# Kernel tuning notes

Hardware: AMD Instinct MI355X
Metric: run time of the kernel (lower is better)

The kernel has to match this reference:

```python
"""Two layers of a conditioned hybrid decoder trunk (Hymba-style parallel head groups).

Each layer (macaron, pre-RMSNorm, adaLN shift/scale/gate from the conditioning vector c):
  h = h + 1/2 * gate1 * SwiGLU_1(mod1(RMSNorm(h)))
  h = h + gate2 * W_out[ SGU_heads(P) || DilatedAttn_heads(P) ],  P = mod2(RMSNorm(h)) @ W_in
  h = h + 1/2 * gate3 * SwiGLU_2(mod3(RMSNorm(h)))
followed by one final RMSNorm.

Mixer A: chunked causal spatial gating unit (gMLP): u * (tril(W_s) v + b) inside 128-position chunks, 4 heads of 128 channels.
Mixer B: causal LongNet mixture of dilated sliding-window attentions, 8 heads of 64 with rotary; each head runs the
(window, dilation) patterns (128,1), (512,4), (2048,16) on residue-class subsequences (keys gathered by stride) and the
branch outputs are combined weighted by their softmax denominators.

Inputs: x (BATCH, SEQ, D_MODEL), c (BATCH, D_MODEL), per-layer stacked weights. Output: (BATCH, SEQ, D_MODEL).
"""
import math
import jax, jax.numpy as jnp
from jax import lax

D_MODEL = 1024
BATCH = 8
SEQ = 4096
DEPTH = 2

MIX_WIDTH = D_MODEL
SGU_WIDTH = MIX_WIDTH // 2
SGU_HEADS = 4
SGU_HEAD_DIM = SGU_WIDTH // SGU_HEADS
CHUNK = 128
ATT_WIDTH = MIX_WIDTH - SGU_WIDTH
ATT_HEADS = 8
ATT_HEAD_DIM = ATT_WIDTH // ATT_HEADS
DILATED_PATTERNS = ((128, 1), (512, 4), (2048, 16))
ATT_BLOCK = 128
ROPE_THETA = 10000.0
D_FF = 2816
IN_WIDTH = 2 * SGU_WIDTH + 3 * ATT_WIDTH
N_ADA = 9
EPS = 1e-6


def rmsnorm(x, g):
    xf = x.astype(jnp.float32)
    y = xf * lax.rsqrt(jnp.mean(xf * xf, axis=-1, keepdims=True) + EPS)
    return (y * g.astype(jnp.float32)).astype(x.dtype)


def modulate(h, shift, scale):
    return h * (1.0 + scale[:, None, :]) + shift[:, None, :]


def swiglu(y, w_gate, w_up, w_down):
    return (jax.nn.silu(y @ w_gate) * (y @ w_up)) @ w_down


def rope_tables(S, dh, dtype):
    inv = ROPE_THETA ** (-jnp.arange(0, dh, 2, dtype=jnp.float32) / dh)
    ang = jnp.arange(S, dtype=jnp.float32)[:, None] * inv[None, :]
    ang = jnp.concatenate([ang, ang], axis=-1)
    return jnp.cos(ang)[:, None, :].astype(dtype), jnp.sin(ang)[:, None, :].astype(dtype)


def apply_rope(t, cos, sin):
    half = t.shape[-1] // 2
    rot = jnp.concatenate([-t[..., half:], t[..., :half]], axis=-1)
    return t * cos + rot * sin


def spatial_gating(u, v, ln_g, ln_b, w_s, b_s):
    """Chunked causal gMLP spatial gating. u, v: (B,S,H,dh); w_s: (H,CHUNK,CHUNK); b_s: (H,CHUNK)."""
    B, S, H, dh = u.shape
    u = jax.nn.gelu(u)
    v = jax.nn.gelu(v)
    vf = v.astype(jnp.float32)
    mu = jnp.mean(vf, axis=-1, keepdims=True)
    var = jnp.mean(jnp.square(vf - mu), axis=-1, keepdims=True)
    vn = ((vf - mu) * lax.rsqrt(var + EPS)).astype(v.dtype) * ln_g + ln_b
    vc = vn.reshape(B, S // CHUNK, CHUNK, H, dh)
    causal = jnp.tril(jnp.ones((CHUNK, CHUNK), dtype=bool))
    ws = jnp.where(causal[None], w_s, jnp.zeros_like(w_s))
    z = jnp.einsum('hij,bnjhc->bnihc', ws, vc) + b_s.T[None, None, :, :, None]
    return u * z.reshape(B, S, H, dh)


def dilated_branch(q, k, v, window, dil):
    """Causal dilated sliding-window attention: query t attends t - i*dil, i = 0..window//dil.
    q,k,v: (B,S,H,dh). Returns output (B,S,H,dh) f32 and log-sum-exp (B,S,H) f32."""
    B, S, H, dh = q.shape
    n_back = window // dil
    span = dil * ATT_BLOCK
    S_pad = -(-S // span) * span
    L = S_pad // dil
    nb = L // ATT_BLOCK

    def to_blocks(t):
        t = jnp.pad(t, ((0, 0), (0, S_pad - S), (0, 0), (0, 0)))
        t = t.reshape(B, L, dil, H, dh).transpose(0, 2, 3, 1, 4)
        return t.reshape(B, dil, H, nb, ATT_BLOCK, dh)

    def with_prev(t):
        prev = jnp.concatenate([jnp.zeros_like(t[:, :, :, :1]), t[:, :, :, :-1]], axis=3)
        return jnp.concatenate([prev, t], axis=4)

    qb = to_blocks(q)
    kk = with_prev(to_blocks(k))
    vv = with_prev(to_blocks(v))
    s = jnp.einsum('brhnqd,brhnkd->brhnqk', qb, kk,
                   preferred_element_type=jnp.float32) * (1.0 / math.sqrt(dh))
    qi = jnp.arange(ATT_BLOCK)[:, None]
    ki = jnp.arange(2 * ATT_BLOCK)[None, :]
    diff = qi + ATT_BLOCK - ki
    band = (diff >= 0) & (diff <= n_back)
    valid = (jnp.arange(nb)[:, None, None] > 0) | (ki[None] >= ATT_BLOCK)
    mask = band[None] & valid
    s = jnp.where(mask, s, -jnp.inf)
    m = jnp.max(s, axis=-1, keepdims=True)
    p = jnp.exp(s - m)
    den = jnp.sum(p, axis=-1, keepdims=True)
    o = jnp.einsum('brhnqk,brhnkd->brhnqd', p, vv.astype(jnp.float32)) / den
    lse = (m + jnp.log(den))[..., 0]
    o = o.reshape(B, dil, H, L, dh).transpose(0, 3, 1, 2, 4).reshape(B, S_pad, H, dh)[:, :S]
    lse = lse.reshape(B, dil, H, L).transpose(0, 3, 1, 2).reshape(B, S_pad, H)[:, :S]
    return o, lse


def dilated_mixture(q, k, v):
    outs, lses = [], []
    for window, dil in DILATED_PATTERNS:
        o, lse = dilated_branch(q, k, v, window, dil)
        outs.append(o)
        lses.append(lse)
    w = jax.nn.softmax(jnp.stack(lses, axis=0), axis=0)
    o = jnp.sum(w[..., None] * jnp.stack(outs, axis=0), axis=0)
    return o.astype(q.dtype)


def setup_inputs(seed: int = 0) -> dict:
    key = jax.random.key(seed)
    ks = jax.random.split(key, 20)
    f32 = jnp.float32
    nrm = lambda k, shape, scale: jax.random.normal(k, shape, f32) * scale
    return {
        "x": nrm(ks[0], (BATCH, SEQ, D_MODEL), 1.0),
        "c": nrm(ks[1], (BATCH, D_MODEL), 1.0),
        "ada_w": nrm(ks[2], (DEPTH, D_MODEL, N_ADA * D_MODEL), D_MODEL ** -0.5),
        "ada_b": nrm(ks[3], (DEPTH, N_ADA * D_MODEL), 0.02),
        "norm_g": 1.0 + nrm(ks[4], (DEPTH, 3, D_MODEL), 0.02),
        "ffn1_wg": nrm(ks[5], (DEPTH, D_MODEL, D_FF), D_MODEL ** -0.5),
        "ffn1_wu": nrm(ks[6], (DEPTH, D_MODEL, D_FF), D_MODEL ** -0.5),
        "ffn1_wd": nrm(ks[7], (DEPTH, D_FF, D_MODEL), D_FF ** -0.5),
        "ffn2_wg": nrm(ks[8], (DEPTH, D_MODEL, D_FF), D_MODEL ** -0.5),
        "ffn2_wu": nrm(ks[9], (DEPTH, D_MODEL, D_FF), D_MODEL ** -0.5),
        "ffn2_wd": nrm(ks[10], (DEPTH, D_FF, D_MODEL), D_FF ** -0.5),
        "w_in": nrm(ks[11], (DEPTH, D_MODEL, IN_WIDTH), D_MODEL ** -0.5),
        "sgu_ln_g": 1.0 + nrm(ks[12], (DEPTH, SGU_HEADS, SGU_HEAD_DIM), 0.02),
        "sgu_ln_b": nrm(ks[13], (DEPTH, SGU_HEADS, SGU_HEAD_DIM), 0.02),
        "sgu_w": nrm(ks[14], (DEPTH, SGU_HEADS, CHUNK, CHUNK), CHUNK ** -0.5),
        "sgu_b": 1.0 + nrm(ks[15], (DEPTH, SGU_HEADS, CHUNK), 0.02),
        "w_out": nrm(ks[16], (DEPTH, MIX_WIDTH, D_MODEL), MIX_WIDTH ** -0.5),
        "final_g": 1.0 + nrm(ks[17], (D_MODEL,), 0.02),
    }


def reference(x, c, ada_w, ada_b, norm_g, ffn1_wg, ffn1_wu, ffn1_wd, ffn2_wg, ffn2_wu, ffn2_wd,
              w_in, sgu_ln_g, sgu_ln_b, sgu_w, sgu_b, w_out, final_g):
    B, S, D = x.shape
    cos, sin = rope_tables(S, ATT_HEAD_DIM, x.dtype)
    c_act = jax.nn.silu(c)
    h = x
    for l in range(DEPTH):
        mod = c_act @ ada_w[l] + ada_b[l]
        sh1, sc1, g1, sh2, sc2, g2, sh3, sc3, g3 = jnp.split(mod, N_ADA, axis=-1)

        y = modulate(rmsnorm(h, norm_g[l, 0]), sh1, sc1)
        h = h + 0.5 * g1[:, None, :] * swiglu(y, ffn1_wg[l], ffn1_wu[l], ffn1_wd[l])

        y = modulate(rmsnorm(h, norm_g[l, 1]), sh2, sc2)
        proj = y @ w_in[l]
        u_a, v_a, q_b, k_b, v_b = jnp.split(
            proj, [SGU_WIDTH, 2 * SGU_WIDTH, 2 * SGU_WIDTH + ATT_WIDTH, 2 * SGU_WIDTH + 2 * ATT_WIDTH], axis=-1)
        u_a = u_a.reshape(B, S, SGU_HEADS, SGU_HEAD_DIM)
        v_a = v_a.reshape(B, S, SGU_HEADS, SGU_HEAD_DIM)
        out_a = spatial_gating(u_a, v_a, sgu_ln_g[l], sgu_ln_b[l], sgu_w[l], sgu_b[l])
        q_b = apply_rope(q_b.reshape(B, S, ATT_HEADS, ATT_HEAD_DIM), cos, sin)
        k_b = apply_rope(k_b.reshape(B, S, ATT_HEADS, ATT_HEAD_DIM), cos, sin)
        v_b = v_b.reshape(B, S, ATT_HEADS, ATT_HEAD_DIM)
        out_b = dilated_mixture(q_b, k_b, v_b)
        mixed = jnp.concatenate([out_a.reshape(B, S, SGU_WIDTH), out_b.reshape(B, S, ATT_WIDTH)], axis=-1)
        h = h + g2[:, None, :] * (mixed @ w_out[l])

        y = modulate(rmsnorm(h, norm_g[l, 2]), sh3, sc3)
        h = h + 0.5 * g3[:, None, :] * swiglu(y, ffn2_wg[l], ffn2_wu[l], ffn2_wd[l])
    return rmsnorm(h, final_g)
```

## Files before the change

### kernel.hip

```cpp
#include <hip/hip_runtime.h>
#include <hip/hip_cooperative_groups.h>
#include <cstdio>
namespace cg = cooperative_groups;

#define LAS __attribute__((address_space(3)))
#define DI __device__ __forceinline__
typedef unsigned short bf16_t;
typedef short bf16x8 __attribute__((ext_vector_type(8)));
typedef short s16x4 __attribute__((ext_vector_type(4)));
typedef float f32x4 __attribute__((ext_vector_type(4)));
typedef float f32x2 __attribute__((ext_vector_type(2)));
typedef float f32x16 __attribute__((ext_vector_type(16)));
typedef unsigned u32x4 __attribute__((ext_vector_type(4)));
typedef unsigned u32x2 __attribute__((ext_vector_type(2)));

constexpr int DM = 1024, NB = 8, SEQ = 4096, MTOK = NB * SEQ, FF = 2816, INW = 2560, NADA = 9;
constexpr int NTHR = 512;
constexpr float EPS = 1e-6f;

constexpr size_t SZ_UP = (size_t)2 * FF * DM * 2;
constexpr size_t SZ_DN = (size_t)DM * FF * 2;
constexpr size_t SZ_IN = (size_t)INW * DM * 2;
constexpr size_t SZ_OUT = (size_t)DM * DM * 2;
constexpr size_t WS_UP = 0;
constexpr size_t WS_DN = WS_UP + 4 * SZ_UP;
constexpr size_t WS_IN = WS_DN + 4 * SZ_DN;
constexpr size_t WS_OUT = WS_IN + 2 * SZ_IN;
constexpr size_t WS_SGUW = WS_OUT + 2 * SZ_OUT;
constexpr size_t WS_MOD = WS_SGUW + (size_t)2 * 4 * 128 * 128 * 2;
constexpr size_t WS_ROPE = WS_MOD + (size_t)2 * 8 * 9216 * 4;
constexpr size_t WS_Y = WS_ROPE + (size_t)4096 * 32 * 8;
constexpr size_t WS_PG = WS_Y + (size_t)MTOK * DM * 2;
constexpr size_t WS_MIX = WS_PG + (size_t)MTOK * FF * 2;
constexpr size_t WS_BUP = WS_MIX + (size_t)MTOK * DM * 2;
constexpr size_t WS_BIN = WS_BUP + (size_t)4 * 8 * 2 * FF * 4;
constexpr size_t WS_BAR = WS_BIN + (size_t)2 * 8 * INW * 4;
constexpr size_t WS_SSQ = WS_BAR + 16384;
constexpr size_t ZERO_BYTES = 16384 + (size_t)7 * MTOK * 4;
constexpr size_t WS_END = WS_BAR + ZERO_BYTES;

struct Params {
    const float *x, *c, *ada_w, *ada_b, *norm_g, *f1g, *f1u, *f1d, *f2g, *f2u, *f2d, *w_in, *sgu_ln_g, *sgu_ln_b, *sgu_w, *sgu_b, *w_out, *final_g;
    float* out; unsigned char* ws;
};

DI int launder_v(int x) { asm volatile("" : "+v"(x)); return x; }
template <class T> DI T* launder_p(T* q) { size_t z = 0; asm volatile("" : "+s"(z)); return (T*)((unsigned char*)q + z); }
DI float bf2f(unsigned short v) { return __uint_as_float((unsigned)v << 16); }
DI unsigned short f2bf(float f) { unsigned u = __float_as_uint(f); u += 0x7fffu + ((u >> 16) & 1u); return (unsigned short)(u >> 16); }
DI unsigned cvt_pk_bf16(float lo, float hi) { unsigned r; asm("v_cvt_pk_bf16_f32 %0, %1, %2" : "=v"(r) : "v"(lo), "v"(hi)); return r; }
DI float fast_exp2(float x) { return __builtin_amdgcn_exp2f(x); }
DI float fast_rcp(float x) { return __builtin_amdgcn_rcpf(x); }
DI float silu_f(float x) { return x * fast_rcp(1.0f + fast_exp2(-1.4426950409f * x)); }
DI float gelu_tanh_f(float x) { const float t = 0.7978845608f * (x + 0.044715f * x * x * x); return x * fast_rcp(1.0f + fast_exp2(-2.8853900818f * t)); }

namespace pg8 {
constexpr int BM = 256, BK = 64, HALF = 128, HTB = HALF * BK * 2, STAGE_BYTES = 8 * HTB, NXCD = 8, WGM = 8;
DI int lds_byte(int r, int c) { const int st = (r >> 4) * 2 + (c >> 5), rr = r & 15, cc = c & 31, ob = rr * 64 + cc * 2; return st * 1024 + (ob ^ (((ob >> 9) & 1) << 5)); }
DI void stage_rc(int b, int& R, int& C) { const int st = b / 1024, sb = b % 1024, swz = sb ^ (((sb >> 9) & 1) << 5); R = (st >> 1) * 16 + swz / 64; C = (st & 1) * 32 + (swz % 64) / 2; }
DI int perm32(int rho) { const int n = rho >> 4, i = rho & 15; return 8 * (i >> 2) + 4 * n + (i & 3); }
struct Unit { int pm, pn; };
struct Gemm { const bf16_t* A; const bf16_t* Bt; int M, N, K; };
struct StaticOrder {
    int nM, nN, nwg, G, c;
    DI void init(int M, int N, int G_, int c_) { nM = M / BM; nN = N / BM; nwg = nM * nN; G = G_; c = c_; }
    DI bool next(int i, Unit& u) const {
        const long L = (long)i * G + c; if (L >= nwg) return false;
        int wgid = (int)L; { const int q = nwg / NXCD, r = nwg % NXCD, xcd = wgid % NXCD, off = wgid / NXCD; wgid = (xcd < r ? xcd * (q + 1) : r * (q + 1) + (xcd - r) * q) + off; }
        const int nig = WGM * nN, gid = wgid / nig, fm = gid * WGM, gsz = (nM - fm) < WGM ? (nM - fm) : WGM;
        u.pm = fm + ((wgid % nig) % gsz); u.pn = (wgid % nig) / gsz; return true;
    }
};

template <class Epi>
DI void gemm_phase(LAS unsigned char* lds, const Gemm g, const StaticOrder& S, const Epi& E) {
    const int tid = launder_v(threadIdx.x), wid = __builtin_amdgcn_readfirstlane(tid >> 6), lane = tid & 63, wr = wid >> 2, wc = wid & 3, fr = lane & 15, fq = lane >> 4;
    const int K = g.K, nt = K / BK;
    unsigned voffA[2], voffB[2];
#pragma unroll
    for (int i = 0; i < 2; ++i) { int R, C; stage_rc(tid * 16 + i * 8192, R, C); const int Rb = Epi::PERM ? ((R & ~31) + perm32(R & 31)) : R;
        voffA[i] = (unsigned)(R * K + C) * 2u; voffB[i] = (unsigned)(Rb * K + C) * 2u; }
    const size_t kstep = (size_t)(BK * 2);
    const size_t hstep = (size_t)HALF * K * 2;
    const size_t tstep = 2 * hstep;
    const unsigned ldsw = (unsigned)wid * 1024u;
    const int aoff = lds_byte(wr * 64 + fr, fq * 8), boff = lds_byte(wc * 32 + fr, fq * 8);
#define PG8_SA(b, h) (((b) * 2 + (h)) * HTB)
// ... 54 lines not shown
        E(acc, cur, wr, wc, fr, fq);
        if (!has_next) break;
#pragma unroll
        for (int a = 0; a < 2; ++a)
#pragma unroll
            for (int b = 0; b < 2; ++b)
#pragma unroll
                for (int m = 0; m < 4; ++m)
#pragma unroll
                    for (int n = 0; n < 2; ++n) acc[a][b][m][n] = (f32x4){0.f, 0.f, 0.f, 0.f};
        cur = nxt; cA = nA; cB = nB; ++ui;
    }
    PG8_WAIT_V(0);
    if (wr == 0) PG8_BAR;
    PG8_BAR;
#undef PG8_SA
#undef PG8_SB
#undef PG8_STAGE
#undef PG8_LDA
#undef PG8_LDB
#undef PG8_MMA
#undef PG8_WAIT_V
#undef PG8_WAIT_L
#undef PG8_BAR
#undef PG8_SCHED
}
}

struct EpiSwiglu {
    static constexpr bool PERM = true;
    bf16_t* G; const float* ssq; const float* bias;
    DI void operator()(const f32x4 (&acc)[2][2][4][2], const pg8::Unit& u, int wr, int wc, int fr, int fq) const {
        const int row0 = u.pm * 256 + wr * 64 + fr, col0 = u.pn * 128 + wc * 32 + 8 * fq, b = (u.pm * 256) / SEQ;
        const float* bp = bias + (size_t)b * (2 * FF) + u.pn * 256 + wc * 32 + 8 * fq;
        const f32x4 bg0 = *(const f32x4*)bp, bg1 = *(const f32x4*)(bp + 4), bu0 = *(const f32x4*)(bp + 128), bu1 = *(const f32x4*)(bp + 132);
        float sq[8];
#pragma unroll
        for (int i = 0; i < 8; ++i) sq[i] = ssq[row0 + (i >> 2) * 128 + (i & 3) * 16];
#pragma unroll
        for (int ai = 0; ai < 2; ++ai)
#pragma unroll
            for (int m = 0; m < 4; ++m) {
                bf16_t* rowp = G + (size_t)(row0 + ai * 128 + m * 16) * FF + col0;
                const float rstd = rsqrtf(sq[ai * 4 + m] * (1.0f / DM) + EPS);
                const f32x4 g0 = acc[ai][0][m][0] * rstd + bg0, g1 = acc[ai][0][m][1] * rstd + bg1, u0 = acc[ai][1][m][0] * rstd + bu0, u1 = acc[ai][1][m][1] * rstd + bu1;
                u32x4 w;
                w.x = cvt_pk_bf16(silu_f(g0[0]) * u0[0], silu_f(g0[1]) * u0[1]); w.y = cvt_pk_bf16(silu_f(g0[2]) * u0[2], silu_f(g0[3]) * u0[3]);
                w.z = cvt_pk_bf16(silu_f(g1[0]) * u1[0], silu_f(g1[1]) * u1[1]); w.w = cvt_pk_bf16(silu_f(g1[2]) * u1[2], silu_f(g1[3]) * u1[3]);
                *(u32x4*)rowp = w;
            }
    }
};
struct EpiResid {
    static constexpr bool PERM = false;
    const float* hin; float* hout; const float* gate;
    bf16_t* ynext; float* ssqn; const float* gnext; const float* scnext;
    float gscale, pad_;
    DI void operator()(const f32x4 (&acc)[2][2][4][2], const pg8::Unit& u, int wr, int wc, int fr, int fq) const {
        const int row0 = u.pm * 256 + wr * 64 + fr, col0 = u.pn * 256 + wc * 32 + 4 * fq, b = (u.pm * 256) / SEQ;
        const bool has_y = ynext != nullptr;
        f32x4 gv[2][2], gm[2][2];
#pragma unroll
        for (int bj = 0; bj < 2; ++bj)
#pragma unroll
            for (int n = 0; n < 2; ++n) {
                gv[bj][n] = *(const f32x4*)(gate + (size_t)b * (NADA * DM) + col0 + bj * 128 + n * 16) * gscale;
                gm[bj][n] = *(const f32x4*)(gnext + col0 + bj * 128 + n * 16) * (*(const f32x4*)(scnext + (size_t)b * (NADA * DM) + col0 + bj * 128 + n * 16) + 1.0f);
            }
        f32x4 hv[2][2];
        { const size_t off = (size_t)row0 * DM + col0;
#pragma unroll
          for (int bj = 0; bj < 2; ++bj)
#pragma unroll
              for (int n = 0; n < 2; ++n) hv[bj][n] = *(const f32x4*)(hin + off + bj * 128 + n * 16); }
#pragma unroll
        for (int it = 0; it < 8; ++it) {
            const int ai = it >> 2, m = it & 3;
            const size_t off = (size_t)(row0 + ai * 128 + m * 16) * DM + col0;
            f32x4 hn2[2][2];
            if (it < 7) { const size_t off2 = (size_t)(row0 + ((it + 1) >> 2) * 128 + ((it + 1) & 3) * 16) * DM + col0;
#pragma unroll
                for (int bj = 0; bj < 2; ++bj)
#pragma unroll
                    for (int n = 0; n < 2; ++n) hn2[bj][n] = *(const f32x4*)(hin + off2 + bj * 128 + n * 16); }
            __builtin_amdgcn_sched_barrier(0);
            float rs = 0.f;
#pragma unroll
            for (int bj = 0; bj < 2; ++bj)
#pragma unroll
                for (int n = 0; n < 2; ++n) {
                    const f32x4 hn = hv[bj][n] + gv[bj][n] * acc[ai][bj][m][n];
                    *(f32x4*)(hout + off + bj * 128 + n * 16) = hn;
                    rs += hn[0] * hn[0] + hn[1] * hn[1] + hn[2] * hn[2] + hn[3] * hn[3];
                    if (has_y) { const f32x4 a = hn * gm[bj][n]; u32x2 w; w.x = cvt_pk_bf16(a[0], a[1]); w.y = cvt_pk_bf16(a[2], a[3]); *(u32x2*)(ynext + off + bj * 128 + n * 16) = w; }
                }
            rs += __shfl_xor(rs, 16); rs += __shfl_xor(rs, 32);
            if (fq == 0) (void)__hip_atomic_fetch_add(ssqn + row0 + ai * 128 + m * 16, rs, __ATOMIC_RELAXED, __HIP_MEMORY_SCOPE_AGENT);
            if (it < 7) {
#pragma unroll
                for (int bj = 0; bj < 2; ++bj)
#pragma unroll
                    for (int n = 0; n < 2; ++n) hv[bj][n] = hn2[bj][n]; }
        }
    }
};
struct EpiIn {
    static constexpr bool PERM = true;
    bf16_t* P; const float* rope; const float* ssq; const float* bias;
    DI void operator()(const f32x4 (&acc)[2][2][4][2], const pg8::Unit& u, int wr, int wc, int fr, int fq) const {
        const int row0 = u.pm * 256 + wr * 64 + fr, col0 = u.pn * 256 + wc * 32 + 8 * fq, kind = u.pn >> 1, b = (u.pm * 256) / SEQ;
        const int i0 = 16 * (wc & 1) + 4 * fq;
        const bool is_rope = (kind == 2 || kind == 3);
        const float* bp = bias + (size_t)b * INW + col0;
        const f32x4 bv00 = *(const f32x4*)bp, bv01 = *(const f32x4*)(bp + 4), bv10 = *(const f32x4*)(bp + 128), bv11 = *(const f32x4*)(bp + 132);
        float sq[8];
#pragma unroll
        for (int i = 0; i < 8; ++i) sq[i] = ssq[row0 + (i >> 2) * 128 + (i & 3) * 16];
        const float qs = (kind == 2) ? 0.125f * 1.4426950409f : 1.0f;
        f32x4 cs0 = {1.f, 0.f, 1.f, 0.f}, cs1 = {1.f, 0.f, 1.f, 0.f};
        if (is_rope) { const f32x4* rp = (const f32x4*)(rope + ((size_t)(row0 & (SEQ - 1)) * 32 + i0) * 2); cs0 = rp[0]; cs1 = rp[1]; }
#pragma unroll
        for (int it = 0; it < 8; ++it) {
            const int ai = it >> 2, m = it & 3;
            const int row = row0 + ai * 128 + m * 16;
            bf16_t* rowp = P + (size_t)row * INW + col0;
            const float rstd = rsqrtf(sq[it] * (1.0f / DM) + EPS);
            f32x4 cn0 = cs0, cn1 = cs1;
            if (is_rope && it < 7) { const int row2 = row0 + ((it + 1) >> 2) * 128 + ((it + 1) & 3) * 16;
                const f32x4* rp = (const f32x4*)(rope + ((size_t)(row2 & (SEQ - 1)) * 32 + i0) * 2); cn0 = rp[0]; cn1 = rp[1]; }
            __builtin_amdgcn_sched_barrier(0);
#pragma unroll
            for (int bj = 0; bj < 2; ++bj) {
                f32x4 v0 = acc[ai][bj][m][0] * rstd + (bj ? bv10 : bv00), v1 = acc[ai][bj][m][1] * rstd + (bj ? bv11 : bv01);
                if (kind <= 1) {
#pragma unroll
                    for (int j = 0; j < 4; ++j) { v0[j] = gelu_tanh_f(v0[j]); v1[j] = gelu_tanh_f(v1[j]); }
                } else if (kind <= 3) {
#pragma unroll
                    for (int j = 0; j < 4; ++j) { const float cj = (j < 2 ? cs0 : cs1)[(j & 1) * 2], sj = (j < 2 ? cs0 : cs1)[(j & 1) * 2 + 1];
                        const float x1 = v0[j], x2 = v1[j]; v0[j] = (x1 * cj - x2 * sj) * qs; v1[j] = (x2 * cj + x1 * sj) * qs; }
                }
                u32x4 w; w.x = cvt_pk_bf16(v0[0], v0[1]); w.y = cvt_pk_bf16(v0[2], v0[3]); w.z = cvt_pk_bf16(v1[0], v1[1]); w.w = cvt_pk_bf16(v1[2], v1[3]);
                *(u32x4*)(rowp + bj * 128) = w;
            }
            cs0 = cn0; cs1 = cn1;
        }
    }
};

DI void tr_tile(const float* src, int ld_src, int srccol0, int k0, bf16_t* dst, int ld_dst, int n0, bool rperm, LAS float* tile, int tid) {
#pragma unroll
    for (int i = 0; i < 2; ++i) {
        const int idx = tid + i * NTHR, row = idx >> 4, c4 = idx & 15;
        const f32x4 v = *(const f32x4*)(src + (size_t)(k0 + row) * ld_src + srccol0 + c4 * 4);
        LAS float* t = tile + row * 65 + c4 * 4; t[0] = v[0]; t[1] = v[1]; t[2] = v[2]; t[3] = v[3];
// ... 27 lines not shown
#pragma unroll
            for (int b = 0; b < 8; ++b) { a[b][0] = 0.f; a[b][1] = 0.f; }
            const float* w = p.ada_w + (size_t)l * DM * (NADA * DM) + (size_t)(kg * 64) * (NADA * DM) + cb * 64 + cp * 2;
#pragma unroll 4
            for (int k = 0; k < 64; ++k) {
                const f32x2 wv = *(const f32x2*)(w + (size_t)k * (NADA * DM));
#pragma unroll
                for (int b = 0; b < 8; ++b) { const float sv = s[b * DM + kg * 64 + k]; a[b][0] += sv * wv.x; a[b][1] += sv * wv.y; }
            }
#pragma unroll
            for (int b = 0; b < 8; ++b) { red[(kg * 8 + b) * 64 + cp * 2] = a[b][0]; red[(kg * 8 + b) * 64 + cp * 2 + 1] = a[b][1]; }
            __syncthreads();
            { const int b = tid >> 6, col = tid & 63; float sum = 0.f;
#pragma unroll
              for (int g = 0; g < 16; ++g) sum += red[(g * 8 + b) * 64 + col];
              const int n = cb * 64 + col;
              ((float*)(ws + WS_MOD))[((size_t)l * 8 + b) * (NADA * DM) + n] = sum + p.ada_b[(size_t)l * (NADA * DM) + n]; }
            __syncthreads();
        } else if (it < IT_MOD + IT_ROPE) {
            const int idx = (it - IT_MOD) * NTHR + tid, pos = idx >> 5, i = idx & 31;
            const float inv = exp2f(-(float)i * (13.287712379549449f / 32.0f));
            const float ang = (float)pos * inv;
            const double rev = (double)ang * 0.15915494309189535;
            const float fr = (float)(rev - floor(rev));
            f32x2 cs; cs.x = __builtin_amdgcn_cosf(fr); cs.y = __builtin_amdgcn_sinf(fr);
            ((f32x2*)(ws + WS_ROPE))[idx] = cs;
        } else if (it < IT_UP0) {
            const int idx = (it - IT_MOD - IT_ROPE) * NTHR + tid, j = idx & 127, i = (idx >> 7) & 127;
            ((bf16_t*)(ws + WS_SGUW))[idx] = (j <= i) ? f2bf(p.sgu_w[idx]) : (bf16_t)0;
        } else if (it < IT_DN0) {
            const int r = it - IT_UP0, lf = r / T_UP, t = r % T_UP, nb = t >> 4, kb = t & 15, l = lf >> 1, f = lf & 1;
            const int n0 = nb * 64, tl = n0 >> 8, half = (n0 >> 7) & 1, j0 = n0 & 127;
            const float* src = (f ? (half ? p.f2u : p.f2g) : (half ? p.f1u : p.f1g)) + (size_t)l * DM * FF;
            tr_tile(src, FF, tl * 128 + j0, kb * 64, (bf16_t*)(ws + WS_UP + (size_t)lf * SZ_UP), DM, n0, false, (LAS float*)lds, tid);
        } else if (it < IT_IN0) {
            const int r = it - IT_DN0, lf = r / T_DN, t = r % T_DN, nb = t / 44, kb = t % 44, l = lf >> 1, f = lf & 1;
            const float* src = (f ? p.f2d : p.f1d) + (size_t)l * FF * DM;
            tr_tile(src, DM, nb * 64, kb * 64, (bf16_t*)(ws + WS_DN + (size_t)lf * SZ_DN), FF, nb * 64, false, (LAS float*)lds, tid);
        } else if (it < IT_OUT0) {
            const int r = it - IT_IN0, l = r / T_IN, t = r % T_IN, nb = t >> 4, kb = t & 15, n0 = nb * 64;
            tr_tile(p.w_in + (size_t)l * DM * INW, INW, n0, kb * 64, (bf16_t*)(ws + WS_IN + (size_t)l * SZ_IN), DM, n0, (n0 >= 1024 && n0 < 2048), (LAS float*)lds, tid);
        } else {
            const int r = it - IT_OUT0, l = r / T_OUT, t = r % T_OUT, nb = t >> 4, kb = t & 15;
            tr_tile(p.w_out + (size_t)l * DM * DM, DM, nb * 64, kb * 64, (bf16_t*)(ws + WS_OUT + (size_t)l * SZ_OUT), DM, nb * 64, false, (LAS float*)lds, tid);
        }
    }
}

DI float wave_sum(float v) {
#pragma unroll
    for (int o = 32; o >= 1; o >>= 1) v += __shfl_xor(v, o);
    return v;
}
DI void norm0_phase(const float* h, const float* g, const float* sc, bf16_t* y, float* ssq, int tid) {
    tid = launder_v(tid);
    const int wave = tid >> 6, lane = tid & 63;
    for (int row = blockIdx.x * 8 + wave; row < MTOK; row += gridDim.x * 8) {
        const int b = row / SEQ;
        const float* hp = h + (size_t)row * DM;
        f32x4 v[4]; float ss = 0.f;
#pragma unroll
        for (int i = 0; i < 4; ++i) { v[i] = *(const f32x4*)(hp + i * 256 + lane * 4); ss += v[i][0] * v[i][0] + v[i][1] * v[i][1] + v[i][2] * v[i][2] + v[i][3] * v[i][3]; }
        ss = wave_sum(ss);
        if (lane == 0) ssq[row] = ss;
#pragma unroll
        for (int i = 0; i < 4; ++i) {
            const int col = i * 256 + lane * 4;
            const f32x4 gv = *(const f32x4*)(g + col), sv = *(const f32x4*)(sc + (size_t)b * (NADA * DM) + col);
            const f32x4 o = v[i] * gv * (sv + 1.0f);
            u32x2 w; w.x = cvt_pk_bf16(o[0], o[1]); w.y = cvt_pk_bf16(o[2], o[3]);
            *(u32x2*)(y + (size_t)row * DM + col) = w;
        }
    }
}
DI void bias_phase(unsigned char* ws, int tid) {
    tid = launder_v(tid);
    const int wave = tid >> 6, lane = tid & 63;
    const float* mod = (const float*)(ws + WS_MOD);
    for (int ri = blockIdx.x * 8 + wave; ri < 4 * 2 * FF + 2 * INW; ri += gridDim.x * 8) {
        const bf16_t* bt; const float* sh; float* outp; int bstride;
        if (ri < 4 * 2 * FF) { const int lf = ri / (2 * FF), n = ri % (2 * FF), l = lf >> 1, sb = (lf & 1) * 2;
            bt = (const bf16_t*)(ws + WS_UP + (size_t)lf * SZ_UP) + (size_t)n * DM; sh = mod + (size_t)l * 8 * (NADA * DM) + (3 * sb) * DM;
            outp = (float*)(ws + WS_BUP) + (size_t)lf * 8 * (2 * FF) + n; bstride = 2 * FF;
        } else { const int r2 = ri - 4 * 2 * FF, l = r2 / INW, n = r2 % INW;
            bt = (const bf16_t*)(ws + WS_IN + (size_t)l * SZ_IN) + (size_t)n * DM; sh = mod + (size_t)l * 8 * (NADA * DM) + 3 * DM;
            outp = (float*)(ws + WS_BIN) + (size_t)l * 8 * INW + n; bstride = INW; }
        float w[16];
#pragma unroll
        for (int i = 0; i < 2; ++i) { const u32x4 q = *(const u32x4*)(bt + lane * 16 + 8 * i);
#pragma unroll
            for (int k = 0; k < 4; ++k) { w[8 * i + 2 * k] = __uint_as_float(q[k] << 16); w[8 * i + 2 * k + 1] = __uint_as_float(q[k] & 0xffff0000u); } }
        float res = 0.f;
#pragma unroll
        for (int b = 0; b < 8; ++b) {
            float d = 0.f;
#pragma unroll
            for (int i = 0; i < 4; ++i) { const f32x4 sv = *(const f32x4*)(sh + (size_t)b * (NADA * DM) + lane * 16 + 4 * i); d += sv[0] * w[4 * i] + sv[1] * w[4 * i + 1] + sv[2] * w[4 * i + 2] + sv[3] * w[4 * i + 3]; }
            d = wave_sum(d);
            res = (lane == b) ? d : res;
        }
        if (lane < 8) outp[(size_t)lane * bstride] = res;
    }
}
DI void final_norm_phase(float* h, const float* g, const float* ssq, int tid) {
    const int wave = tid >> 6, lane = tid & 63;
    for (int row = blockIdx.x * 8 + wave; row < MTOK; row += gridDim.x * 8) {
        float* hp = h + (size_t)row * DM;
        const float rstd = rsqrtf(ssq[row] * (1.0f / DM) + EPS);
#pragma unroll
        for (int i = 0; i < 4; ++i) { const int col = i * 256 + lane * 4; const f32x4 gv = *(const f32x4*)(g + col); *(f32x4*)(hp + col) = *(const f32x4*)(hp + col) * rstd * gv; }
    }
}

#define MFMA32(a, b, c) __builtin_amdgcn_mfma_f32_32x32x16_bf16((a), (b), (c), 0, 0, 0)
DI bf16x8 pack8(const f32x16& x, int s) {
    u32x4 p; p.x = cvt_pk_bf16(x[8 * s], x[8 * s + 1]); p.y = cvt_pk_bf16(x[8 * s + 2], x[8 * s + 3]); p.z = cvt_pk_bf16(x[8 * s + 4], x[8 * s + 5]); p.w = cvt_pk_bf16(x[8 * s + 6], x[8 * s + 7]);
    return __builtin_bit_cast(bf16x8, p);
}

DI void sgu_item(const Params& p, int l, int item, LAS unsigned char* lds, int tid) {
    tid = launder_v(tid); unsigned char* wsl = launder_p(p.ws);
    const bf16_t* P = (const bf16_t*)(wsl + WS_PG); bf16_t* mixed = (bf16_t*)(wsl + WS_MIX);
    const int b = item >> 7, rem = item & 127, chunk = rem >> 2, hh = rem & 3;
    const size_t T0 = (size_t)b * SEQ + chunk * 128;
    {
        const int j = tid >> 2, qd = tid & 3;
        const bf16_t* vp = P + (T0 + j) * INW + 512 + 128 * hh + 32 * qd;
        float v[32];
#pragma unroll
        for (int i = 0; i < 4; ++i) { const u32x4 w = *(const u32x4*)(vp + 8 * i);
#pragma unroll
            for (int k = 0; k < 4; ++k) { v[8 * i + 2 * k] = __uint_as_float(w[k] << 16); v[8 * i + 2 * k + 1] = __uint_as_float(w[k] & 0xffff0000u); } }
        float sum = 0.f;
#pragma unroll
        for (int i = 0; i < 32; ++i) sum += v[i];
        sum += __shfl_xor(sum, 1); sum += __shfl_xor(sum, 2);
        const float mu = sum * (1.0f / 128.0f);
        float sq = 0.f;
#pragma unroll
        for (int i = 0; i < 32; ++i) { const float d = v[i] - mu; sq += d * d; }
        sq += __shfl_xor(sq, 1); sq += __shfl_xor(sq, 2);
        const float rstd = rsqrtf(sq * (1.0f / 128.0f) + EPS);
        const float* lg = p.sgu_ln_g + ((size_t)l * 4 + hh) * 128 + 32 * qd; const float* lb = p.sgu_ln_b + ((size_t)l * 4 + hh) * 128 + 32 * qd;
#pragma unroll
        for (int i = 0; i < 32; ++i) { const float o = (v[i] - mu) * rstd * lg[i] + lb[i]; *(LAS bf16_t*)(lds + (32 * qd + i) * 272 + j * 2) = f2bf(o); }
    }
    __syncthreads();
    {
        const int wave = __builtin_amdgcn_readfirstlane(tid >> 6), lane = tid & 63, r = lane & 31, h = lane >> 5;
        const int c0 = 32 * (wave & 3);
        const bf16_t* Wsb = (const bf16_t*)(wsl + WS_SGUW) + ((size_t)l * 4 + hh) * 128 * 128;
#pragma unroll
        for (int q = 0; q < 2; ++q) {
            const int itile = (wave < 4) ? (q ? 3 : 0) : (q ? 2 : 1), i0 = 32 * itile;
            f32x16 acc;
#pragma unroll
            for (int i = 0; i < 16; ++i) acc[i] = 0.f;
            const bf16_t* wrow = Wsb + (size_t)(i0 + r) * 128 + 8 * h;
            const LAS unsigned char* arow = lds + (c0 + r) * 272 + 16 * h;
            for (int ks = 0; ks < 2 * (itile + 1); ++ks) {
                const bf16x8 af = *(const LAS bf16x8*)(arow + ks * 32);
                const bf16x8 bfr = *(const bf16x8*)(wrow + ks * 16);
                acc = MFMA32(af, bfr, acc);
// ... 103 lines not shown
                const float lp = Lse[tl], mx = fmaxf(lp, lse), wp = fast_exp2(lp - mx), wn = fast_exp2(lse - mx), den = wp + wn, iden = fast_rcp(den);
                fp = wp * iden; fn = fn * wn * iden; lse = mx + __builtin_amdgcn_logf(den);
            }
            if (br < 2) { if (h == 0) Lse[tl] = lse; }
            bf16_t* grow = mixed + ((size_t)b * SEQ + sp * 512 + tl) * DM + 512 + 64 * hd + 4 * h;
#pragma unroll
            for (int dt = 0; dt < 2; ++dt)
#pragma unroll
                for (int g = 0; g < 4; ++g) {
                    float v0 = (dt ? o1 : o0)[4 * g] * fn, v1 = (dt ? o1 : o0)[4 * g + 1] * fn, v2 = (dt ? o1 : o0)[4 * g + 2] * fn, v3 = (dt ? o1 : o0)[4 * g + 3] * fn;
                    if (br > 0) { const u32x2 pw = *(const LAS u32x2*)(orow + 64 * dt + 16 * g);
                        v0 += fp * __uint_as_float(pw.x << 16); v1 += fp * __uint_as_float(pw.x & 0xffff0000u); v2 += fp * __uint_as_float(pw.y << 16); v3 += fp * __uint_as_float(pw.y & 0xffff0000u); }
                    u32x2 w; w.x = cvt_pk_bf16(v0, v1); w.y = cvt_pk_bf16(v2, v3);
                    if (br < 2) *(LAS u32x2*)(orow + 64 * dt + 16 * g) = w; else *(u32x2*)(grow + 32 * dt + 8 * g) = w;
                }
        }
        __syncthreads();
    }
}


#define XB_TMO      128
#define XB_XCNT(j)  (256  + 64 * (j))
#define XB_XSUB(j)  (1280 + 64 * (j))
#define XB_XGEN(j)  (2304 + 64 * (j))
#define XB_TOP      3328
#define XB_TOPGEN   3392
#define XCD_BAR_WORDS 3456
#define XB_SPIN_CAP (1u << 20)
DI unsigned xb_ld(unsigned* p)              { return __hip_atomic_load(p, __ATOMIC_RELAXED, __HIP_MEMORY_SCOPE_AGENT); }
DI unsigned xb_add(unsigned* p, unsigned v) { return __hip_atomic_fetch_add(p, v, __ATOMIC_RELAXED, __HIP_MEMORY_SCOPE_AGENT); }
DI unsigned xb_xcc_id() { return (unsigned)__builtin_amdgcn_s_getreg((3 << 11) | 20) & 0xFu; }
#define XB_SPIN(cond, bar) do { unsigned _sp = 0; while (cond) { __builtin_amdgcn_s_sleep(1); \
    if ((++_sp & 255u) == 0u) { if (xb_ld(&(bar)[XB_TMO])) break; if (_sp > XB_SPIN_CAP) { atomicAdd(&(bar)[XB_TMO], 1u); break; } } } } while (0)
struct XcdBarrier { unsigned* bar; unsigned x; volatile LAS unsigned* st; };
DI XcdBarrier xcd_barrier_post(unsigned* bar, volatile LAS unsigned* st) {
    XcdBarrier b; b.bar = bar; b.x = xb_xcc_id(); b.st = st;
    if (threadIdx.x == 0) (void)xb_add(&bar[XB_XCNT(b.x)], 1u);
    return b;
}
DI void xcd_barrier_complete(unsigned* bar, unsigned x, unsigned& nloc, unsigned& nx) {
    const unsigned G = gridDim.x * gridDim.y * gridDim.z;
    unsigned sum, cnt, mine, sp = 0u;
    for (;;) {
        sum = 0u; cnt = 0u; mine = 0u;
#pragma unroll
        for (unsigned j = 0; j < 16; ++j) { const unsigned c = xb_ld(&bar[XB_XCNT(j)]); sum += c; cnt += (c > 0u) ? 1u : 0u; mine = (j == x) ? c : mine; }
        if (sum == G) break;
        __builtin_amdgcn_s_sleep(1);
        if ((++sp & 255u) == 0u) { if (xb_ld(&bar[XB_TMO])) break; if (sp > XB_SPIN_CAP) { atomicAdd(&bar[XB_TMO], 1u); break; } }
    }
    nloc = mine > 0u ? mine : 1u; nx = cnt > 0u ? cnt : 1u;
}
DI void xcd_barrier(const XcdBarrier& b) {
    asm volatile("s_waitcnt vmcnt(0)" ::: "memory");
    __syncthreads();
    if (threadIdx.x == 0) {
        unsigned* bar = b.bar;
        __builtin_amdgcn_s_waitcnt(0);
        unsigned nloc = b.st[0], nx = b.st[1];
        if (nloc == 0u) { xcd_barrier_complete(bar, b.x, nloc, nx); b.st[0] = nloc; b.st[1] = nx; }
        const unsigned old = xb_add(&bar[XB_XSUB(b.x)], 1u);
        const unsigned gen = old / nloc;
        if (old + 1u == (gen + 1u) * nloc) {
            __builtin_amdgcn_fence(__ATOMIC_RELEASE, "agent");
            asm volatile("s_waitcnt vmcnt(0)" ::: "memory");
            const unsigned og = xb_add(&bar[XB_TOP], 1u);
            const unsigned tg = og / nx;
            if (og + 1u == (tg + 1u) * nx) xb_add(&bar[XB_TOPGEN], 1u);
            else XB_SPIN(xb_ld(&bar[XB_TOPGEN]) == tg, bar);
            __builtin_amdgcn_fence(__ATOMIC_ACQUIRE, "agent");
            xb_add(&bar[XB_XGEN(b.x)], 1u);
            asm volatile("s_waitcnt vmcnt(0)" ::: "memory");
        } else {
            XB_SPIN(xb_ld(&bar[XB_XGEN(b.x)]) == gen, bar);
            __builtin_amdgcn_fence(__ATOMIC_ACQUIRE, "agent");
            asm volatile("s_waitcnt vmcnt(0)" ::: "memory");
        }
    }
    __syncthreads();
}

__global__ void __launch_bounds__(NTHR, 2) fwd_megakernel(Params p) {
    extern __shared__ __attribute__((aligned(16))) unsigned char smem[];
    LAS unsigned char* lds = (LAS unsigned char*)smem;
    cg::grid_group grid = cg::this_grid();
    const int tid = threadIdx.x;
    unsigned char* ws = p.ws;
    volatile LAS unsigned* bst = (volatile LAS unsigned*)(lds + 131072);
    if (tid < 4) bst[tid] = 0u;
    __syncthreads();
    const XcdBarrier xbar = xcd_barrier_post((unsigned*)(ws + WS_BAR), bst);

    prelude_phase(p, lds, tid);
    grid.sync();
    norm0_phase(p.x, p.norm_g, (const float*)(ws + WS_MOD) + DM, (bf16_t*)(ws + WS_Y), (float*)(ws + WS_SSQ), tid);
    bias_phase(ws, tid);
    xcd_barrier(xbar);

    for (int l = 0; l < 2; ++l) {
        for (int sb = 0; sb < 3; ++sb) {
            ws = launder_p(ws);
            const float* mod = (const float*)(ws + WS_MOD);
            const float* modl = mod + (size_t)l * 8 * (NADA * DM);
            bf16_t* Y = (bf16_t*)(ws + WS_Y); bf16_t* PG = (bf16_t*)(ws + WS_PG);
            const int slot = l * 3 + sb;
            float* ssq = (float*)(ws + WS_SSQ);
            const float* hin = (slot == 0) ? p.x : p.out;
            const bf16_t* A2; const bf16_t* B2; int K2; float gsc;
            if (sb != 1) {
                const int lf = l * 2 + (sb >> 1);
                pg8::Gemm g{Y, (const bf16_t*)(ws + WS_UP + (size_t)lf * SZ_UP), MTOK, 2 * FF, DM};
                pg8::StaticOrder S; S.init(MTOK, 2 * FF, (int)gridDim.x, (int)blockIdx.x);
                EpiSwiglu E{PG, ssq + (size_t)slot * MTOK, (const float*)(ws + WS_BUP) + (size_t)lf * 8 * (2 * FF)};
                pg8::gemm_phase<EpiSwiglu>(lds, g, S, E);
                xcd_barrier(xbar);
                A2 = PG; B2 = (const bf16_t*)(ws + WS_DN + (size_t)lf * SZ_DN); K2 = FF; gsc = 0.5f;
            } else {
                pg8::Gemm g{Y, (const bf16_t*)(ws + WS_IN + (size_t)l * SZ_IN), MTOK, INW, DM};
                pg8::StaticOrder S; S.init(MTOK, INW, (int)gridDim.x, (int)blockIdx.x);
                EpiIn E{PG, (const float*)(ws + WS_ROPE), ssq + (size_t)slot * MTOK, (const float*)(ws + WS_BIN) + (size_t)l * 8 * INW};
                pg8::gemm_phase<EpiIn>(lds, g, S, E);
                xcd_barrier(xbar);
                for (int it = blockIdx.x; it < 1024; it += gridDim.x) sgu_item(p, l, it, lds, tid);
                for (int it = blockIdx.x; it < 512; it += gridDim.x) attn_item(p, it, lds, tid);
                xcd_barrier(xbar);
                A2 = (const bf16_t*)(ws + WS_MIX); B2 = (const bf16_t*)(ws + WS_OUT + (size_t)l * SZ_OUT); K2 = DM; gsc = 1.0f;
            }
            {
                const int ns = slot + 1, nl = ns / 3, nsb = ns % 3;
                pg8::Gemm g{A2, B2, MTOK, DM, K2};
                pg8::StaticOrder S; S.init(MTOK, DM, (int)gridDim.x, (int)blockIdx.x);
                EpiResid E{hin, p.out, modl + (3 * sb + 2) * DM, (ns < 6) ? Y : (bf16_t*)nullptr, ssq + (size_t)ns * MTOK,
                           p.norm_g + (size_t)(ns < 6 ? ns : 0) * DM, mod + (size_t)(ns < 6 ? nl : 0) * 8 * (NADA * DM) + (3 * nsb + 1) * DM, gsc, 0.f};
                pg8::gemm_phase<EpiResid>(lds, g, S, E);
                xcd_barrier(xbar);
            }
        }
    }
    final_norm_phase(p.out, p.final_g, (const float*)(ws + WS_SSQ) + (size_t)6 * MTOK, tid);
}

constexpr int LDS_BYTES = 131072 + 16;
extern "C" void kernel_launch(void* const* d_in, const int* in_sizes, int n_in, void* d_out, int out_size, void* d_ws, size_t ws_size, hipStream_t stream) {
    static int grid_blocks = 0;
    if (!grid_blocks) {
        int dev = 0, cus = 0, per_cu = 0;
        hipGetDevice(&dev);
        hipDeviceGetAttribute(&cus, hipDeviceAttributeMultiprocessorCount, dev);
        hipFuncSetAttribute((const void*)fwd_megakernel, hipFuncAttributeMaxDynamicSharedMemorySize, LDS_BYTES);
        hipOccupancyMaxActiveBlocksPerMultiprocessor(&per_cu, (const void*)fwd_megakernel, NTHR, LDS_BYTES);
        if (per_cu < 1) per_cu = 1;
        grid_blocks = cus * per_cu;
        if (ws_size < WS_END) fprintf(stderr, "kernel_launch: workspace too small (%zu < %zu)\n", ws_size, (size_t)WS_END);
    }
    Params p{};
    p.x = (const float*)d_in[0]; p.c = (const float*)d_in[1]; p.ada_w = (const float*)d_in[2]; p.ada_b = (const float*)d_in[3]; p.norm_g = (const float*)d_in[4];
    p.f1g = (const float*)d_in[5]; p.f1u = (const float*)d_in[6]; p.f1d = (const float*)d_in[7]; p.f2g = (const float*)d_in[8]; p.f2u = (const float*)d_in[9]; p.f2d = (const float*)d_in[10];
    p.w_in = (const float*)d_in[11]; p.sgu_ln_g = (const float*)d_in[12]; p.sgu_ln_b = (const float*)d_in[13]; p.sgu_w = (const float*)d_in[14]; p.sgu_b = (const float*)d_in[15];
    p.w_out = (const float*)d_in[16]; p.final_g = (const float*)d_in[17];
    p.out = (float*)d_out; p.ws = (unsigned char*)d_ws;
    (void)hipMemsetAsync((unsigned char*)d_ws + WS_BAR, 0, ZERO_BYTES, stream);
    void* args[] = {&p};
    hipError_t e = hipLaunchCooperativeKernel((const void*)fwd_megakernel, dim3(grid_blocks), dim3(NTHR), args, LDS_BYTES, stream);
    if (e != hipSuccess) fprintf(stderr, "cooperative launch failed: %s (grid %d)\n", hipGetErrorString(e), grid_blocks);
}
```

Baseline: 3.502 ms.

## Store residual stream in bf16 workspace instead of fp32 output buffer

The residual hidden state is now kept as bf16 in a new workspace buffer rather than as fp32 in the output array. The residual epilogue reads and writes packed bf16 with a permuted column layout and a three-deep rotating prefetch, norm0 writes the initial bf16 copy, and the final norm converts back to fp32 into the output. This halves residual read/write traffic in the six residual GEMM epilogues. In exchange the residual accumulates bf16 rounding error at every update, which may break tolerance against the fp32-residual reference.

```diff
diff --git a/kernel.hip b/kernel.hip
--- a/kernel.hip
+++ b/kernel.hip
@@ -32,7 +32,8 @@
 constexpr size_t WS_Y = WS_ROPE + (size_t)4096 * 32 * 8;
 constexpr size_t WS_PG = WS_Y + (size_t)MTOK * DM * 2;
 constexpr size_t WS_MIX = WS_PG + (size_t)MTOK * FF * 2;
-constexpr size_t WS_BUP = WS_MIX + (size_t)MTOK * DM * 2;
+constexpr size_t WS_H = WS_MIX + (size_t)MTOK * DM * 2;
+constexpr size_t WS_BUP = WS_H + (size_t)MTOK * DM * 2;
 constexpr size_t WS_BIN = WS_BUP + (size_t)4 * 8 * 2 * FF * 4;
 constexpr size_t WS_BAR = WS_BIN + (size_t)2 * 8 * INW * 4;
 constexpr size_t WS_SSQ = WS_BAR + 16384;
@@ -193,55 +194,54 @@
     }
 };
 struct EpiResid {
-    static constexpr bool PERM = false;
-    const float* hin; float* hout; const float* gate;
+    static constexpr bool PERM = true;
+    const bf16_t* hin; bf16_t* hout; const float* gate;
     bf16_t* ynext; float* ssqn; const float* gnext; const float* scnext;
     float gscale, pad_;
     DI void operator()(const f32x4 (&acc)[2][2][4][2], const pg8::Unit& u, int wr, int wc, int fr, int fq) const {
-        const int row0 = u.pm * 256 + wr * 64 + fr, col0 = u.pn * 256 + wc * 32 + 4 * fq, b = (u.pm * 256) / SEQ;
+        const int row0 = u.pm * 256 + wr * 64 + fr, col0 = u.pn * 256 + wc * 32 + 8 * fq, b = (u.pm * 256) / SEQ;
         const bool has_y = ynext != nullptr;
         f32x4 gv[2][2], gm[2][2];
 #pragma unroll
         for (int bj = 0; bj < 2; ++bj)
 #pragma unroll
             for (int n = 0; n < 2; ++n) {
-                gv[bj][n] = *(const f32x4*)(gate + (size_t)b * (NADA * DM) + col0 + bj * 128 + n * 16) * gscale;
-                gm[bj][n] = *(const f32x4*)(gnext + col0 + bj * 128 + n * 16) * (*(const f32x4*)(scnext + (size_t)b * (NADA * DM) + col0 + bj * 128 + n * 16) + 1.0f);
-            }
-        f32x4 hv[2][2];
-        { const size_t off = (size_t)row0 * DM + col0;
-#pragma unroll
-          for (int bj = 0; bj < 2; ++bj)
-#pragma unroll
-              for (int n = 0; n < 2; ++n) hv[bj][n] = *(const f32x4*)(hin + off + bj * 128 + n * 16); }
+                gv[bj][n] = *(const f32x4*)(gate + (size_t)b * (NADA * DM) + col0 + bj * 128 + n * 4) * gscale;
+                gm[bj][n] = *(const f32x4*)(gnext + col0 + bj * 128 + n * 4) * (*(const f32x4*)(scnext + (size_t)b * (NADA * DM) + col0 + bj * 128 + n * 4) + 1.0f);
+            }
+        u32x4 hb[3][2];
+#pragma unroll
+        for (int r = 0; r < 3; ++r) { const size_t off = (size_t)(row0 + r * 16) * DM + col0;
+#pragma unroll
+          for (int bj = 0; bj < 2; ++bj) hb[r][bj] = *(const u32x4*)(hin + off + bj * 128); }
 #pragma unroll
         for (int it = 0; it < 8; ++it) {
             const int ai = it >> 2, m = it & 3;
             const size_t off = (size_t)(row0 + ai * 128 + m * 16) * DM + col0;
-            f32x4 hn2[2][2];
-            if (it < 7) { const size_t off2 = (size_t)(row0 + ((it + 1) >> 2) * 128 + ((it + 1) & 3) * 16) * DM + col0;
-#pragma unroll
-                for (int bj = 0; bj < 2; ++bj)
-#pragma unroll
-                    for (int n = 0; n < 2; ++n) hn2[bj][n] = *(const f32x4*)(hin + off2 + bj * 128 + n * 16); }
+            u32x4 wh[2], wy[2]; float rs = 0.f;
+#pragma unroll
+            for (int bj = 0; bj < 2; ++bj) {
+                const u32x4 q = hb[it % 3][bj];
+                f32x4 h0 = {__uint_as_float(q.x << 16), __uint_as_float(q.x & 0xffff0000u), __uint_as_float(q.y << 16), __uint_as_float(q.y & 0xffff0000u)};
+                f32x4 h1 = {__uint_as_float(q.z << 16), __uint_as_float(q.z & 0xffff0000u), __uint_as_float(q.w << 16), __uint_as_float(q.w & 0xffff0000u)};
+                h0 += gv[bj][0] * acc[ai][bj][m][0]; h1 += gv[bj][1] * acc[ai][bj][m][1];
+                rs += h0[0] * h0[0] + h0[1] * h0[1] + h0[2] * h0[2] + h0[3] * h0[3] + h1[0] * h1[0] + h1[1] * h1[1] + h1[2] * h1[2] + h1[3] * h1[3];
+                wh[bj].x = cvt_pk_bf16(h0[0], h0[1]); wh[bj].y = cvt_pk_bf16(h0[2], h0[3]); wh[bj].z = cvt_pk_bf16(h1[0], h1[1]); wh[bj].w = cvt_pk_bf16(h1[2], h1[3]);
+                const f32x4 a0 = h0 * gm[bj][0], a1 = h1 * gm[bj][1];
+                wy[bj].x = cvt_pk_bf16(a0[0], a0[1]); wy[bj].y = cvt_pk_bf16(a0[2], a0[3]); wy[bj].z = cvt_pk_bf16(a1[0], a1[1]); wy[bj].w = cvt_pk_bf16(a1[2], a1[3]);
+            }
             __builtin_amdgcn_sched_barrier(0);
-            float rs = 0.f;
-#pragma unroll
-            for (int bj = 0; bj < 2; ++bj)
-#pragma unroll
-                for (int n = 0; n < 2; ++n) {
-                    const f32x4 hn = hv[bj][n] + gv[bj][n] * acc[ai][bj][m][n];
-                    *(f32x4*)(hout + off + bj * 128 + n * 16) = hn;
-                    rs += hn[0] * hn[0] + hn[1] * hn[1] + hn[2] * hn[2] + hn[3] * hn[3];
-                    if (has_y) { const f32x4 a = hn * gm[bj][n]; u32x2 w; w.x = cvt_pk_bf16(a[0], a[1]); w.y = cvt_pk_bf16(a[2], a[3]); *(u32x2*)(ynext + off + bj * 128 + n * 16) = w; }
-                }
+            if (it < 5) { const size_t off2 = (size_t)(row0 + ((it + 3) >> 2) * 128 + ((it + 3) & 3) * 16) * DM + col0;
+#pragma unroll
+                for (int bj = 0; bj < 2; ++bj) hb[it % 3][bj] = *(const u32x4*)(hin + off2 + bj * 128); }
+            __builtin_amdgcn_sched_barrier(0);
+#pragma unroll
+            for (int bj = 0; bj < 2; ++bj) {
+                *(u32x4*)(hout + off + bj * 128) = wh[bj];
+                if (has_y) *(u32x4*)(ynext + off + bj * 128) = wy[bj];
+            }
             rs += __shfl_xor(rs, 16); rs += __shfl_xor(rs, 32);
             if (fq == 0) (void)__hip_atomic_fetch_add(ssqn + row0 + ai * 128 + m * 16, rs, __ATOMIC_RELAXED, __HIP_MEMORY_SCOPE_AGENT);
-            if (it < 7) {
-#pragma unroll
-                for (int bj = 0; bj < 2; ++bj)
-#pragma unroll
-                    for (int n = 0; n < 2; ++n) hv[bj][n] = hn2[bj][n]; }
         }
     }
 };
@@ -375,7 +375,7 @@
     for (int o = 32; o >= 1; o >>= 1) v += __shfl_xor(v, o);
     return v;
 }
-DI void norm0_phase(const float* h, const float* g, const float* sc, bf16_t* y, float* ssq, int tid) {
+DI void norm0_phase(const float* h, const float* g, const float* sc, bf16_t* y, float* ssq, bf16_t* hb, int tid) {
     tid = launder_v(tid);
     const int wave = tid >> 6, lane = tid & 63;
     for (int row = blockIdx.x * 8 + wave; row < MTOK; row += gridDim.x * 8) {
@@ -393,6 +393,8 @@
             const f32x4 o = v[i] * gv * (sv + 1.0f);
             u32x2 w; w.x = cvt_pk_bf16(o[0], o[1]); w.y = cvt_pk_bf16(o[2], o[3]);
             *(u32x2*)(y + (size_t)row * DM + col) = w;
+            u32x2 wx; wx.x = cvt_pk_bf16(v[i][0], v[i][1]); wx.y = cvt_pk_bf16(v[i][2], v[i][3]);
+            *(u32x2*)(hb + (size_t)row * DM + col) = wx;
         }
     }
 }
@@ -425,13 +427,20 @@
         if (lane < 8) outp[(size_t)lane * bstride] = res;
     }
 }
-DI void final_norm_phase(float* h, const float* g, const float* ssq, int tid) {
+DI void final_norm_phase(const bf16_t* h, float* out, const float* g, const float* ssq, int tid) {
+    tid = launder_v(tid);
     const int wave = tid >> 6, lane = tid & 63;
     for (int row = blockIdx.x * 8 + wave; row < MTOK; row += gridDim.x * 8) {
-        float* hp = h + (size_t)row * DM;
         const float rstd = rsqrtf(ssq[row] * (1.0f / DM) + EPS);
 #pragma unroll
-        for (int i = 0; i < 4; ++i) { const int col = i * 256 + lane * 4; const f32x4 gv = *(const f32x4*)(g + col); *(f32x4*)(hp + col) = *(const f32x4*)(hp + col) * rstd * gv; }
+        for (int i = 0; i < 2; ++i) {
+            const int col = i * 512 + lane * 8;
+            const u32x4 q = *(const u32x4*)(h + (size_t)row * DM + col);
+            const f32x4 g0 = *(const f32x4*)(g + col), g1 = *(const f32x4*)(g + col + 4);
+            const f32x4 h0 = {__uint_as_float(q.x << 16), __uint_as_float(q.x & 0xffff0000u), __uint_as_float(q.y << 16), __uint_as_float(q.y & 0xffff0000u)};
+            const f32x4 h1 = {__uint_as_float(q.z << 16), __uint_as_float(q.z & 0xffff0000u), __uint_as_float(q.w << 16), __uint_as_float(q.w & 0xffff0000u)};
+            *(f32x4*)(out + (size_t)row * DM + col) = h0 * rstd * g0; *(f32x4*)(out + (size_t)row * DM + col + 4) = h1 * rstd * g1;
+        }
     }
 }
 
@@ -641,10 +650,11 @@
     }
     nloc = mine > 0u ? mine : 1u; nx = cnt > 0u ? cnt : 1u;
 }
-DI void xcd_barrier(const XcdBarrier& b) {
+DI void xcd_barrier(const XcdBarrier& b0) {
     asm volatile("s_waitcnt vmcnt(0)" ::: "memory");
     __syncthreads();
     if (threadIdx.x == 0) {
+        XcdBarrier b; b.bar = launder_p(b0.bar); b.x = xb_xcc_id(); b.st = b0.st;
         unsigned* bar = b.bar;
         __builtin_amdgcn_s_waitcnt(0);
         unsigned nloc = b.st[0], nx = b.st[1];
@@ -683,7 +693,7 @@
 
     prelude_phase(p, lds, tid);
     grid.sync();
-    norm0_phase(p.x, p.norm_g, (const float*)(ws + WS_MOD) + DM, (bf16_t*)(ws + WS_Y), (float*)(ws + WS_SSQ), tid);
+    norm0_phase(p.x, p.norm_g, (const float*)(ws + WS_MOD) + DM, (bf16_t*)(ws + WS_Y), (float*)(ws + WS_SSQ), (bf16_t*)(ws + WS_H), tid);
     bias_phase(ws, tid);
     xcd_barrier(xbar);
 
@@ -695,7 +705,7 @@
             bf16_t* Y = (bf16_t*)(ws + WS_Y); bf16_t* PG = (bf16_t*)(ws + WS_PG);
             const int slot = l * 3 + sb;
             float* ssq = (float*)(ws + WS_SSQ);
-            const float* hin = (slot == 0) ? p.x : p.out;
+            bf16_t* H = (bf16_t*)(ws + WS_H);
             const bf16_t* A2; const bf16_t* B2; int K2; float gsc;
             if (sb != 1) {
                 const int lf = l * 2 + (sb >> 1);
@@ -720,14 +730,15 @@
                 const int ns = slot + 1, nl = ns / 3, nsb = ns % 3;
                 pg8::Gemm g{A2, B2, MTOK, DM, K2};
                 pg8::StaticOrder S; S.init(MTOK, DM, (int)gridDim.x, (int)blockIdx.x);
-                EpiResid E{hin, p.out, modl + (3 * sb + 2) * DM, (ns < 6) ? Y : (bf16_t*)nullptr, ssq + (size_t)ns * MTOK,
+                EpiResid E{H, H, modl + (3 * sb + 2) * DM, (ns < 6) ? Y : (bf16_t*)nullptr, ssq + (size_t)ns * MTOK,
                            p.norm_g + (size_t)(ns < 6 ? ns : 0) * DM, mod + (size_t)(ns < 6 ? nl : 0) * 8 * (NADA * DM) + (3 * nsb + 1) * DM, gsc, 0.f};
                 pg8::gemm_phase<EpiResid>(lds, g, S, E);
                 xcd_barrier(xbar);
             }
         }
     }
-    final_norm_phase(p.out, p.final_g, (const float*)(ws + WS_SSQ) + (size_t)6 * MTOK, tid);
+    ws = launder_p(ws);
+    final_norm_phase((const bf16_t*)(ws + WS_H), p.out, p.final_g, (const float*)(ws + WS_SSQ) + (size_t)6 * MTOK, tid);
 }
 
 constexpr int LDS_BYTES = 131072 + 16;
```

After: 3.343 ms. -4.5%, faster.
